# Kernel tuning notes

Measured on AMD Instinct MI355X. Metric: run time of the kernel, lower is better.

The kernel has to match this reference:

```python
"""Two-layer bidirectional hybrid encoder trunk (interleaved Griffin RG-LRU / axial-rotary GQA).

Layer i uses token mixer (i mod 2): 0 -> bidirectional RG-LRU recurrent block, 1 -> grouped-query
attention with per-head RMS-normalised q/k and 2-D axial rotary positions. Every layer is
pre-RMSNorm token mixer + residual, then pre-RMSNorm squared-ReLU MLP + residual; one final RMSNorm.

Inputs:  x (BATCH, SEQ, D_MODEL) float32 plus per-layer parameters (stacked on a leading layer axis).
Output:  (BATCH, SEQ, D_MODEL).
"""
import math
import jax, jax.numpy as jnp
from jax import lax

D_MODEL = 1024
BATCH = 16
SEQ = 2048
DEPTH = 2

GRID_W = 64
LRU_WIDTH = D_MODEL
LRU_BLOCKS = 8
LRU_BW = LRU_WIDTH // LRU_BLOCKS
CONV_W = 4
CONV_PAD = (2, 1)
RG_C = 8.0
HEAD_DIM = 128
N_HEADS = D_MODEL // HEAD_DIM
N_KV_HEADS = 2
GROUP = N_HEADS // N_KV_HEADS
Q_BLOCK = 128
ROPE_THETA = 10000.0
AXIS_FREQS = HEAD_DIM // 4
D_FF = 4 * D_MODEL
EPS = 1e-6
N_RG = (DEPTH + 1) // 2
N_AT = DEPTH // 2


def rms_norm(x, g):
    xf = x.astype(jnp.float32)
    y = xf * lax.rsqrt(jnp.mean(xf * xf, axis=-1, keepdims=True) + EPS)
    return (y * g.astype(jnp.float32)).astype(x.dtype)


def rglru_direction(x, w_a, b_a, w_x, b_x, lam, reverse):
    B, L, C = x.shape
    xb = x.reshape(B, L, LRU_BLOCKS, LRU_BW)
    r = jax.nn.sigmoid((jnp.einsum('blhi,hij->blhj', xb, w_a).reshape(B, L, C) + b_a).astype(jnp.float32))
    i = jax.nn.sigmoid((jnp.einsum('blhi,hij->blhj', xb, w_x).reshape(B, L, C) + b_x).astype(jnp.float32))
    log_a = -RG_C * r * jax.nn.softplus(-lam.astype(jnp.float32))
    a = jnp.exp(log_a)
    mult = jnp.sqrt(-jnp.expm1(2.0 * log_a))
    u = mult * (i * x.astype(jnp.float32))

    def combine(p, q):
        a1, b1 = p
        a2, b2 = q
        return a1 * a2, a2 * b1 + b2

    _, h = lax.associative_scan(combine, (a, u), axis=1, reverse=reverse)
    return h.astype(x.dtype)


def rglru_block(h, w_in, conv_w, conv_b, w_a, b_a, w_x, b_x, lam, w_out):
    z = h @ w_in
    gate, rec = jnp.split(z, 2, axis=-1)
    gate = jax.nn.gelu(gate)
    rec = lax.conv_general_dilated(rec, conv_w, window_strides=(1,), padding=[CONV_PAD],
                                   dimension_numbers=('NWC', 'WIO', 'NWC'),
                                   feature_group_count=LRU_WIDTH) + conv_b
    y = (rglru_direction(rec, w_a[0], b_a[0], w_x[0], b_x[0], lam[0], False)
         + rglru_direction(rec, w_a[1], b_a[1], w_x[1], b_x[1], lam[1], True))
    return (y * gate) @ w_out


def axial_rope_tables(L):
    rows = L // GRID_W
    row = jnp.repeat(jnp.arange(rows, dtype=jnp.float32), GRID_W)
    col = jnp.tile(jnp.arange(GRID_W, dtype=jnp.float32), rows)
    inv = ROPE_THETA ** (-jnp.arange(AXIS_FREQS, dtype=jnp.float32) / AXIS_FREQS)
    ang_r = row[:, None] * inv
    ang_c = col[:, None] * inv
    return (jnp.cos(ang_r)[:, None, :], jnp.sin(ang_r)[:, None, :],
            jnp.cos(ang_c)[:, None, :], jnp.sin(ang_c)[:, None, :])


def rope_half(x, cos, sin):
    x1, x2 = jnp.split(x, 2, axis=-1)
    return jnp.concatenate([x1 * cos - x2 * sin, x2 * cos + x1 * sin], axis=-1)


def apply_axial_rope(x, tabs):
    cr, sr, cc, sc = tabs
    xf = x.astype(jnp.float32)
    xr, xc = jnp.split(xf, 2, axis=-1)
    return jnp.concatenate([rope_half(xr, cr, sr), rope_half(xc, cc, sc)], axis=-1).astype(x.dtype)


def attention_block(h, w_qkv, q_g, k_g, w_o):
    B, L, _ = h.shape
    qkv = h @ w_qkv
    q, k, v = jnp.split(qkv, [N_HEADS * HEAD_DIM, (N_HEADS + N_KV_HEADS) * HEAD_DIM], axis=-1)
    q = rms_norm(q.reshape(B, L, N_HEADS, HEAD_DIM), q_g)
    k = rms_norm(k.reshape(B, L, N_KV_HEADS, HEAD_DIM), k_g)
    v = v.reshape(B, L, N_KV_HEADS, HEAD_DIM)
    tabs = axial_rope_tables(L)
    q = apply_axial_rope(q, tabs)
    k = apply_axial_rope(k, tabs)
    nb = L // Q_BLOCK
    qb = q.reshape(B, nb, Q_BLOCK, N_KV_HEADS, GROUP, HEAD_DIM).transpose(1, 0, 2, 3, 4, 5)
    scale = 1.0 / math.sqrt(HEAD_DIM)

    def attend(qblk):
        s = jnp.einsum('bqkgd,bskd->bkgqs', qblk, k).astype(jnp.float32) * scale
        p = jax.nn.softmax(s, axis=-1).astype(v.dtype)
        return jnp.einsum('bkgqs,bskd->bqkgd', p, v)

    o = lax.map(attend, qb)
    o = o.transpose(1, 0, 2, 3, 4, 5).reshape(B, L, N_HEADS * HEAD_DIM)
    return o @ w_o


def sq_relu_mlp(h, w_up, w_down):
    u = jax.nn.relu(h @ w_up)
    return (u * u) @ w_down


def setup_inputs(seed: int = 0) -> dict:
    key = jax.random.key(seed)
    ks = jax.random.split(key, 24)
    f32 = jnp.float32
    nrm = lambda k, shape, fan_in: jax.random.normal(k, shape, f32) * (fan_in ** -0.5)
    gain = lambda k, shape: 1.0 + 0.02 * jax.random.normal(k, shape, f32)
    small = lambda k, shape: 0.01 * jax.random.normal(k, shape, f32)
    u = jax.random.uniform(ks[10], (N_RG, 2, LRU_WIDTH), f32, 0.9, 0.999)
    s = u ** (1.0 / RG_C)
    lam = jnp.log(s) - jnp.log1p(-s)
    return {
        "x": jax.random.normal(ks[0], (BATCH, SEQ, D_MODEL), f32),
        "norm_mix_g": gain(ks[1], (DEPTH, D_MODEL)),
        "norm_mlp_g": gain(ks[2], (DEPTH, D_MODEL)),
        "rg_w_in": nrm(ks[3], (N_RG, D_MODEL, 2 * LRU_WIDTH), D_MODEL),
        "rg_conv_w": nrm(ks[4], (N_RG, CONV_W, 1, LRU_WIDTH), CONV_W),
        "rg_conv_b": small(ks[5], (N_RG, LRU_WIDTH)),
        "rg_w_a": nrm(ks[6], (N_RG, 2, LRU_BLOCKS, LRU_BW, LRU_BW), LRU_BW),
        "rg_b_a": small(ks[7], (N_RG, 2, LRU_WIDTH)),
        "rg_w_x": nrm(ks[8], (N_RG, 2, LRU_BLOCKS, LRU_BW, LRU_BW), LRU_BW),
        "rg_b_x": small(ks[9], (N_RG, 2, LRU_WIDTH)),
        "rg_lam": lam,
        "rg_w_out": nrm(ks[11], (N_RG, LRU_WIDTH, D_MODEL), LRU_WIDTH),
        "at_w_qkv": nrm(ks[12], (N_AT, D_MODEL, (N_HEADS + 2 * N_KV_HEADS) * HEAD_DIM), D_MODEL),
        "at_q_g": gain(ks[13], (N_AT, HEAD_DIM)),
        "at_k_g": gain(ks[14], (N_AT, HEAD_DIM)),
        "at_w_o": nrm(ks[15], (N_AT, N_HEADS * HEAD_DIM, D_MODEL), N_HEADS * HEAD_DIM),
        "mlp_w_up": nrm(ks[16], (DEPTH, D_MODEL, D_FF), D_MODEL),
        "mlp_w_down": nrm(ks[17], (DEPTH, D_FF, D_MODEL), D_FF),
        "final_g": gain(ks[18], (D_MODEL,)),
    }


def reference(x, norm_mix_g, norm_mlp_g, rg_w_in, rg_conv_w, rg_conv_b, rg_w_a, rg_b_a,
              rg_w_x, rg_b_x, rg_lam, rg_w_out, at_w_qkv, at_q_g, at_k_g, at_w_o,
              mlp_w_up, mlp_w_down, final_g):
    for i in range(DEPTH):
        h = rms_norm(x, norm_mix_g[i])
        j = i // 2
        if i % 2 == 0:
            mix = rglru_block(h, rg_w_in[j], rg_conv_w[j], rg_conv_b[j], rg_w_a[j], rg_b_a[j],
                              rg_w_x[j], rg_b_x[j], rg_lam[j], rg_w_out[j])
        else:
            mix = attention_block(h, at_w_qkv[j], at_q_g[j], at_k_g[j], at_w_o[j])
        x = x + mix
        x = x + sq_relu_mlp(rms_norm(x, norm_mlp_g[i]), mlp_w_up[i], mlp_w_down[i])
    return rms_norm(x, final_g)
```

## Files before the change

### kernel.hip

```cpp
#include <hip/hip_runtime.h>
#include <hip/hip_cooperative_groups.h>
#include <cstdio>
#include <cstdint>
namespace cg = cooperative_groups;

#ifndef ONE_LAUNCH
#define ONE_LAUNCH 1
#endif

#define LAS __attribute__((address_space(3)))
typedef unsigned short bf16_t;
typedef short bf16x8 __attribute__((ext_vector_type(8)));
typedef short s16x4 __attribute__((ext_vector_type(4)));
typedef float f32x4 __attribute__((ext_vector_type(4)));
typedef float f32x2 __attribute__((ext_vector_type(2)));
typedef float f32x16 __attribute__((ext_vector_type(16)));
typedef unsigned u32x4 __attribute__((ext_vector_type(4)));
typedef unsigned u32x2 __attribute__((ext_vector_type(2)));

constexpr int BATCH = 16, SEQ = 2048, DM = 1024, MTOK = BATCH * SEQ, DFF = 4096, NQKV = 1536, NKV = 256;
constexpr float EPS = 1e-6f;
constexpr int NTHREADS = 512, NWAVES = 8;
constexpr int LDS_MAIN = 131072;
constexpr int LDS_RS = LDS_MAIN + 16;
constexpr int LDS_BYTES = LDS_RS + 2048;

constexpr size_t MiB = 1024 * 1024;
constexpr size_t WS_WIN = 0, WS_WOUT = 4 * MiB, WS_WQKV = 6 * MiB, WS_WO = 9 * MiB, WS_WUP0 = 11 * MiB, WS_WUP1 = 19 * MiB,
                 WS_WDN0 = 27 * MiB, WS_WDN1 = 35 * MiB, WS_WG = 43 * MiB, WS_PART = 44 * MiB, WS_BAR = 46 * MiB, WS_HN = 48 * MiB, WS_U = 112 * MiB;
constexpr size_t WS_GATE = WS_U, WS_RECPRE = WS_U + 64 * MiB, WS_Y = WS_U + 128 * MiB, WS_HF = WS_U + 192 * MiB, WS_HB = WS_U + 256 * MiB;
constexpr size_t WS_Q = WS_U, WS_K = WS_U + 64 * MiB, WS_V = WS_U + 80 * MiB;
constexpr size_t WS_END = WS_U + 320 * MiB;

struct P {
    const float* in[19];
    float* out;
    unsigned char* ws;
    int ph_lo, ph_hi;
};
enum { I_X = 0, I_GMIX, I_GMLP, I_WIN, I_CONVW, I_CONVB, I_WA, I_BA, I_WX, I_BX, I_LAM, I_WOUT, I_WQKV, I_QG, I_KG, I_WO, I_WUP, I_WDN, I_FG };

__device__ __forceinline__ int ltid(int wv) { int t = wv * 64 + (int)__builtin_amdgcn_mbcnt_hi(~0u, __builtin_amdgcn_mbcnt_lo(~0u, 0u)); asm volatile("" : "+v"(t)); return t; }
__device__ __forceinline__ int lbid() { int b = blockIdx.x; asm volatile("" : "+s"(b)); return b; }
__device__ __forceinline__ unsigned pk2(float lo, float hi) { unsigned r; asm("v_cvt_pk_bf16_f32 %0, %1, %2" : "=v"(r) : "v"(lo), "v"(hi)); return r; }
__device__ __forceinline__ float bflo(unsigned w) { return __uint_as_float(w << 16); }
__device__ __forceinline__ float bfhi(unsigned w) { return __uint_as_float(w & 0xffff0000u); }
__device__ __forceinline__ float wave_sum(float v) {
#pragma unroll
    for (int o = 1; o < 64; o <<= 1) v += __shfl_xor(v, o);
    return v;
}
__device__ __forceinline__ float fsigmoid(float z) { return __builtin_amdgcn_rcpf(1.0f + __builtin_amdgcn_exp2f(-1.4426950408889634f * z)); }

namespace pg8 {
constexpr int BM = 256, BK = 64, HALF = 128, HTB = HALF * BK * 2, STAGE_BYTES = 8 * HTB, NXCD = 8, WGM = 8;
__host__ __device__ __forceinline__ int lds_byte(int r, int c) { const int st = (r >> 4) * 2 + (c >> 5), rr = r & 15, cc = c & 31, ob = rr * 64 + cc * 2; return st * 1024 + (ob ^ (((ob >> 9) & 1) << 5)); }
__host__ __device__ __forceinline__ void stage_rc(int b, int& R, int& C) { const int st = b / 1024, sb = b % 1024, swz = sb ^ (((sb >> 9) & 1) << 5); R = (st >> 1) * 16 + swz / 64; C = (st & 1) * 32 + (swz % 64) / 2; }
__host__ __device__ __forceinline__ int perm32(int rho) { const int n = rho >> 4, i = rho & 15; return 8 * (i >> 2) + 4 * n + (i & 3); }
struct Unit { int pm, pn; };
struct Gemm { const bf16_t* A; const bf16_t* Bt; int M, N, K; };
struct StaticOrder {
    int nM, nN, nwg, G, c;
    __device__ void init(int M, int N, int G_, int c_) { nM = M / BM; nN = N / BM; nwg = nM * nN; G = G_; c = c_; }
    __device__ bool next(int i, Unit& u) const {
        const long L = (long)i * G + c; if (L >= nwg) return false;
        int wgid = (int)L; { const int q = nwg / NXCD, r = nwg % NXCD, xcd = wgid % NXCD, off = wgid / NXCD; wgid = (xcd < r ? xcd * (q + 1) : r * (q + 1) + (xcd - r) * q) + off; }
        const int nig = WGM * nN, gid = wgid / nig, fm = gid * WGM, gsz = (nM - fm) < WGM ? (nM - fm) : WGM;
        u.pm = fm + ((wgid % nig) % gsz); u.pn = (wgid % nig) / gsz; return true;
    }
};

__device__ __forceinline__ void row_scales_load(const float* part, int row0, int fq, f32x4 (&t)[2][4]);
__device__ __forceinline__ void row_scales_reduce(const f32x4 (&t)[2][4], float (&rs)[2][4]);
template <class Epi>
__device__ __forceinline__ void gemm_phase(LAS unsigned char* lds, const Gemm g, const StaticOrder& S, const Epi& E, int wv) {
    const int tid = ltid(wv), wid = __builtin_amdgcn_readfirstlane(tid >> 6), lane = tid & 63, wr = wid >> 2, wc = wid & 3, fr = lane & 15, fq = lane >> 4;
    const int K = g.K, nt = K / BK;
    unsigned voffA[2], voffB[2];
#pragma unroll
    for (int i = 0; i < 2; ++i) { int R, C; stage_rc(tid * 16 + i * 8192, R, C); const int Rb = Epi::PERM ? ((R & ~31) + perm32(R & 31)) : R;
        voffA[i] = (unsigned)(R * K + C) * 2u; voffB[i] = (unsigned)(Rb * K + C) * 2u; }
    const size_t kstep = (size_t)(BK * 2);
    const size_t hstep = (size_t)HALF * K * 2;
    const size_t tstep = 2 * hstep;
    const unsigned ldsw = (unsigned)wid * 1024u;
    const int aoff = lds_byte(wr * 64 + fr, fq * 8), boff = lds_byte(wc * 32 + fr, fq * 8);
#define PG8_SA(b, h) (((b) * 2 + (h)) * HTB)
#define PG8_SB(b, h) ((4 + (b) * 2 + (h)) * HTB)
#define PG8_STAGE(bufoff, gbase, voff) do { _Pragma("unroll") for (int _i = 0; _i < 2; ++_i) \
        __builtin_amdgcn_global_load_lds((const unsigned*)((const char*)(gbase) + (voff)[_i]), (LAS unsigned*)(lds + (bufoff) + ldsw + _i * 8192), 16, 0, 0); } while (0)
#define PG8_LDA(dst, b, h) do { _Pragma("unroll") for (int m = 0; m < 4; ++m) _Pragma("unroll") for (int k = 0; k < 2; ++k) dst[m][k] = *(const LAS bf16x8*)(lds + PG8_SA(b, h) + aoff + m * 2048 + k * 1024); } while (0)
#define PG8_LDB(dst, b, h) do { _Pragma("unroll") for (int n = 0; n < 2; ++n) _Pragma("unroll") for (int k = 0; k < 2; ++k) dst[n][k] = *(const LAS bf16x8*)(lds + PG8_SB(b, h) + boff + n * 2048 + k * 1024); } while (0)
#define PG8_MMA(ai, bj, At, Bt) do { __builtin_amdgcn_s_setprio(1); _Pragma("unroll") for (int m = 0; m < 4; ++m) _Pragma("unroll") for (int n = 0; n < 2; ++n) _Pragma("unroll") for (int k = 0; k < 2; ++k) \
        acc[ai][bj][m][n] = __builtin_amdgcn_mfma_f32_16x16x32_bf16(Bt[n][k], At[m][k], acc[ai][bj][m][n], 0, 0, 0); __builtin_amdgcn_s_setprio(0); } while (0)
#define PG8_WAIT_V(n) asm volatile("s_waitcnt vmcnt(" #n ")" ::: "memory")
#define PG8_WAIT_L(n) asm volatile("s_waitcnt lgkmcnt(" #n ")" ::: "memory")
#define PG8_BAR __builtin_amdgcn_s_barrier()
#define PG8_SCHED __builtin_amdgcn_sched_barrier(0)
    Unit cur, nxt; int ui = 0;
    if (!S.next(0, cur)) return;
    f32x4 acc[2][2][4][2];
#pragma unroll
    for (int a = 0; a < 2; ++a)
#pragma unroll
        for (int b = 0; b < 2; ++b)
#pragma unroll
            for (int m = 0; m < 4; ++m)
#pragma unroll
                for (int n = 0; n < 2; ++n) acc[a][b][m][n] = (f32x4){0.f, 0.f, 0.f, 0.f};
    bf16x8 At[4][2], B0[2][2], B1[2][2];
    const char* cA = (const char*)g.A + (size_t)cur.pm * tstep; const char* cB = (const char*)g.Bt + (size_t)cur.pn * tstep;
    LAS float* rsl = (LAS float*)(lds + LDS_RS);
#define PG8_RS_LOAD(pm_, ta, tb) do { const float* _pp = E.part + ((size_t)(pm_) * BM + wid * 32 + (lane >> 1)) * 16 + (lane & 1) * 8; ta = *(const f32x4*)_pp; tb = *(const f32x4*)(_pp + 4); } while (0)
#define PG8_RS_PUBLISH(ta, tb, par) do { float _ss = ((ta[0] + ta[1]) + (ta[2] + ta[3])) + ((tb[0] + tb[1]) + (tb[2] + tb[3])); _ss += __shfl_xor(_ss, 1); \
        if (!(lane & 1)) rsl[(par) * 256 + wid * 32 + (lane >> 1)] = rsqrtf(_ss * (1.f / DM) + EPS); } while (0)
    f32x4 ta0, tb0; if constexpr (Epi::ROWSCALE) PG8_RS_LOAD(cur.pm, ta0, tb0);
    PG8_STAGE(PG8_SB(0, 0), cB, voffB); PG8_STAGE(PG8_SA(0, 0), cA, voffA); PG8_STAGE(PG8_SB(0, 1), cB + hstep, voffB); PG8_STAGE(PG8_SA(0, 1), cA + hstep, voffA);
    if (wr == 1) PG8_BAR;
    PG8_WAIT_V(4); PG8_BAR;
    PG8_STAGE(PG8_SB(1, 0), cB + kstep, voffB); PG8_STAGE(PG8_SA(1, 0), cA + kstep, voffA); PG8_STAGE(PG8_SB(1, 1), cB + hstep + kstep, voffB);
    PG8_WAIT_V(6); PG8_BAR;
    if constexpr (Epi::ROWSCALE) PG8_RS_PUBLISH(ta0, tb0, 0);
    for (;;) {
        const bool has_next = S.next(ui + 1, nxt);
        const char* nA = has_next ? (const char*)g.A + (size_t)nxt.pm * tstep : cA; const char* nB = has_next ? (const char*)g.Bt + (size_t)nxt.pn * tstep : cB;
        for (int t = 0; t < nt; t += 2) {
            const bool last = (t == nt - 2);
            const char* a1 = cA + (size_t)(t + 1) * kstep;
            const char* a2 = last ? nA : cA + (size_t)(t + 2) * kstep; const char* b2 = last ? nB : cB + (size_t)(t + 2) * kstep;
            const char* a3 = a2 + kstep; const char* b3 = b2 + kstep;
            PG8_LDB(B0, 0, 0); PG8_SCHED; PG8_LDA(At, 0, 0); PG8_STAGE(PG8_SA(1, 1), a1 + hstep, voffA);
            PG8_WAIT_L(8); PG8_BAR; PG8_WAIT_L(0); PG8_MMA(0, 0, At, B0); PG8_BAR; PG8_SCHED;
            PG8_LDB(B1, 0, 1); PG8_STAGE(PG8_SB(0, 0), b2, voffB);
            PG8_BAR; PG8_WAIT_L(0); PG8_MMA(0, 1, At, B1); PG8_BAR;
            PG8_LDA(At, 0, 1); PG8_STAGE(PG8_SA(0, 0), a2, voffA);
            PG8_BAR; PG8_WAIT_L(0); PG8_MMA(1, 0, At, B0); PG8_BAR; PG8_SCHED;
            PG8_STAGE(PG8_SB(0, 1), b2 + hstep, voffB);
            PG8_WAIT_V(6); PG8_BAR; PG8_MMA(1, 1, At, B1); PG8_BAR;
            PG8_LDB(B0, 1, 0); PG8_SCHED; PG8_LDA(At, 1, 0); PG8_STAGE(PG8_SA(0, 1), a2 + hstep, voffA);
            PG8_WAIT_L(8); PG8_BAR; PG8_WAIT_L(0); PG8_MMA(0, 0, At, B0); PG8_BAR; PG8_SCHED;
            PG8_LDB(B1, 1, 1); PG8_STAGE(PG8_SB(1, 0), b3, voffB);
            PG8_BAR; PG8_WAIT_L(0); PG8_MMA(0, 1, At, B1); PG8_BAR;
            PG8_LDA(At, 1, 1); PG8_STAGE(PG8_SA(1, 0), a3, voffA);
            PG8_BAR; PG8_WAIT_L(0); PG8_MMA(1, 0, At, B0); PG8_BAR; PG8_SCHED;
            PG8_STAGE(PG8_SB(1, 1), b3 + hstep, voffB);
            PG8_WAIT_V(6); PG8_BAR; PG8_MMA(1, 1, At, B1); PG8_BAR;
        }
// ... 31 lines not shown
__device__ __forceinline__ float gelu_tanh(float x) {
    const float y = 1.5957691216057308f * (x + 0.044715f * x * x * x);
    return x * fsigmoid(y);
}
template <int MODE> __device__ __forceinline__ void store8(bf16_t* p, f32x4 v0, f32x4 v1, float rs) {
    f32x2 a = {v0[0], v0[1]}, b = {v0[2], v0[3]}, c = {v1[0], v1[1]}, d = {v1[2], v1[3]};
    a = a * rs; b = b * rs; c = c * rs; d = d * rs;
    if (MODE == 1) {
        a.x = gelu_tanh(a.x); a.y = gelu_tanh(a.y); b.x = gelu_tanh(b.x); b.y = gelu_tanh(b.y); c.x = gelu_tanh(c.x); c.y = gelu_tanh(c.y); d.x = gelu_tanh(d.x); d.y = gelu_tanh(d.y);
    }
    if (MODE == 2) {
        const f32x2 z = {0.f, 0.f};
        a = __builtin_elementwise_max(a, z); b = __builtin_elementwise_max(b, z); c = __builtin_elementwise_max(c, z); d = __builtin_elementwise_max(d, z);
        a = a * a; b = b * b; c = c * c; d = d * d;
    }
    u32x4 w; w.x = pk2(a.x, a.y); w.y = pk2(b.x, b.y); w.z = pk2(c.x, c.y); w.w = pk2(d.x, d.y);
    *(u32x4*)p = w;
}
__device__ __forceinline__ float row_rs(const float* part, int row) {
    const f32x4* pp = (const f32x4*)(part + (size_t)row * 16); const f32x4 a = pp[0], b = pp[1], c = pp[2], d = pp[3];
    const float ss = ((a[0] + a[1]) + (a[2] + a[3])) + ((b[0] + b[1]) + (b[2] + b[3])) + ((c[0] + c[1]) + (c[2] + c[3])) + ((d[0] + d[1]) + (d[2] + d[3]));
    return rsqrtf(ss * (1.f / DM) + EPS);
}
__device__ __forceinline__ void row_scales_load(const float* part, int row0, int fq, f32x4 (&t)[2][4]) {
#pragma unroll
    for (int ai = 0; ai < 2; ++ai)
#pragma unroll
        for (int m = 0; m < 4; ++m) t[ai][m] = *(const f32x4*)(part + (size_t)(row0 + ai * HALF + m * 16) * 16 + fq * 4);
}
__device__ __forceinline__ void row_scales_reduce(const f32x4 (&t)[2][4], float (&rs)[2][4]) {
#pragma unroll
    for (int ai = 0; ai < 2; ++ai)
#pragma unroll
        for (int m = 0; m < 4; ++m) { float ss = (t[ai][m][0] + t[ai][m][1]) + (t[ai][m][2] + t[ai][m][3]); ss += __shfl_xor(ss, 16); ss += __shfl_xor(ss, 32); rs[ai][m] = rsqrtf(ss * (1.f / DM) + EPS); }
}
struct EpiWin {
    static constexpr bool PERM = true, ROWSCALE = true;
    bf16_t* gate; bf16_t* rec; const float* part;
    __device__ __forceinline__ void operator()(const f32x4 (&acc)[2][2][4][2], const Unit& u, int wr, int wc, int fr, int fq, const LAS float* rsl) const {
        const int row0 = u.pm * BM + wr * 64 + fr; const bool isg = u.pn < 4; bf16_t* base = isg ? gate : rec;
        const int col0 = (u.pn & 3) * BM + wc * 32 + 8 * fq;
#pragma unroll
        for (int ai = 0; ai < 2; ++ai)
#pragma unroll
            for (int m = 0; m < 4; ++m) { bf16_t* rowp = base + (size_t)(row0 + ai * HALF + m * 16) * DM + col0; const float rs = rsl[ai * HALF + wr * 64 + m * 16 + fr];
#pragma unroll
                for (int bj = 0; bj < 2; ++bj) { if (isg) store8<1>(rowp + bj * HALF, acc[ai][bj][m][0], acc[ai][bj][m][1], rs); else store8<0>(rowp + bj * HALF, acc[ai][bj][m][0], acc[ai][bj][m][1], rs); } }
    }
};
struct EpiRelu2 {
    static constexpr bool PERM = true, ROWSCALE = true;
    bf16_t* U; const float* part;
    __device__ __forceinline__ void operator()(const f32x4 (&acc)[2][2][4][2], const Unit& u, int wr, int wc, int fr, int fq, const LAS float* rsl) const {
        const int row0 = u.pm * BM + wr * 64 + fr; const int col0 = u.pn * BM + wc * 32 + 8 * fq;
#pragma unroll
        for (int ai = 0; ai < 2; ++ai)
#pragma unroll
            for (int m = 0; m < 4; ++m) { const int row = row0 + ai * HALF + m * 16; bf16_t* rowp = U + (size_t)row * DFF + col0;
                const float rs = rsl[ai * HALF + wr * 64 + m * 16 + fr];
#pragma unroll
                for (int bj = 0; bj < 2; ++bj) store8<2>(rowp + bj * HALF, acc[ai][bj][m][0], acc[ai][bj][m][1], rs); }
    }
};
struct EpiQKV {
    static constexpr bool PERM = true, ROWSCALE = true;
    unsigned char* ws; const float* part;
    __device__ __forceinline__ void operator()(const f32x4 (&acc)[2][2][4][2], const Unit& u, int wr, int wc, int fr, int fq, const LAS float* rsl) const {
// ... 4 lines not shown
        for (int ai = 0; ai < 2; ++ai)
#pragma unroll
            for (int m = 0; m < 4; ++m) { const int row = row0 + ai * HALF + m * 16; bf16_t* rowp = base + (size_t)row * ldc + col0;
                const float rs = rsl[ai * HALF + wr * 64 + m * 16 + fr];
#pragma unroll
                for (int bj = 0; bj < 2; ++bj) store8<0>(rowp + bj * HALF, acc[ai][bj][m][0], acc[ai][bj][m][1], rs); }
    }
};
struct EpiResid {
    static constexpr bool PERM = true, ROWSCALE = false;
    bf16_t* xb; float* part; int stats;
    __device__ __forceinline__ void operator()(const f32x4 (&acc)[2][2][4][2], const Unit& u, int wr, int wc, int fr, int fq, const LAS float* rsl) const {
        const int row0 = u.pm * BM + wr * 64 + fr, col0 = u.pn * BM + wc * 32 + 8 * fq;
        u32x4 bsa[2][4][2];
#pragma unroll
        for (int ai = 0; ai < 2; ++ai)
#pragma unroll
            for (int m = 0; m < 4; ++m)
#pragma unroll
                for (int bj = 0; bj < 2; ++bj) bsa[ai][m][bj] = *(const u32x4*)(xb + (size_t)(row0 + ai * HALF + m * 16) * DM + col0 + bj * HALF);
        asm volatile("" ::: "memory");
#pragma unroll
        for (int ai = 0; ai < 2; ++ai)
#pragma unroll
            for (int m = 0; m < 4; ++m) { const int row = row0 + ai * HALF + m * 16; bf16_t* rowp = xb + (size_t)row * DM + col0;
                float ss = 0.f;
#pragma unroll
                for (int bj = 0; bj < 2; ++bj) { const u32x4 b = bsa[ai][m][bj]; const f32x4 a0 = acc[ai][bj][m][0], a1 = acc[ai][bj][m][1];
                    const float v0 = bflo(b.x) + a0[0], v1 = bfhi(b.x) + a0[1], v2 = bflo(b.y) + a0[2], v3 = bfhi(b.y) + a0[3];
                    const float v4 = bflo(b.z) + a1[0], v5 = bfhi(b.z) + a1[1], v6 = bflo(b.w) + a1[2], v7 = bfhi(b.w) + a1[3];
                    ss += ((v0 * v0 + v1 * v1) + (v2 * v2 + v3 * v3)) + ((v4 * v4 + v5 * v5) + (v6 * v6 + v7 * v7));
                    u32x4 w; w.x = pk2(v0, v1); w.y = pk2(v2, v3); w.z = pk2(v4, v5); w.w = pk2(v6, v7);
                    *(u32x4*)(rowp + bj * HALF) = w; }
                if (stats) { ss += __shfl_xor(ss, 16); ss += __shfl_xor(ss, 32); if (fq == 0) part[(size_t)row * 16 + u.pn * 4 + wc] = ss; } }
    }
};
}

__device__ __forceinline__ void transpose_item(const float* W, int K, int N, bf16_t* WT, int row_off, LAS float* scr, int item, int lane, const float* gk = nullptr) {
    const int nblk = N / 32, kb = item / nblk, nb = item % nblk, k0 = 64 * kb, n0 = 32 * nb;
    float tv[32];
#pragma unroll
    for (int i = 0; i < 32; ++i) tv[i] = W[(size_t)(k0 + 2 * i + (lane >> 5)) * N + n0 + (lane & 31)];
#pragma unroll
    for (int i = 0; i < 32; ++i) scr[(2 * i + (lane >> 5)) * 33 + (lane & 31)] = tv[i];
    asm volatile("s_waitcnt lgkmcnt(0)" ::: "memory");
    const int c = lane & 7;
#pragma unroll
    for (int j = 0; j < 4; ++j) { const int n = (lane >> 3) + 8 * j; const LAS float* s = scr + (8 * c) * 33 + n;
        f32x4 g0 = (f32x4){1.f, 1.f, 1.f, 1.f}, g1 = g0; if (gk) { g0 = *(const f32x4*)(gk + k0 + 8 * c); g1 = *(const f32x4*)(gk + k0 + 8 * c + 4); }
        u32x4 o; o.x = pk2(s[0 * 33] * g0[0], s[1 * 33] * g0[1]); o.y = pk2(s[2 * 33] * g0[2], s[3 * 33] * g0[3]); o.z = pk2(s[4 * 33] * g1[0], s[5 * 33] * g1[1]); o.w = pk2(s[6 * 33] * g1[2], s[7 * 33] * g1[3]);
        *(u32x4*)(WT + (size_t)(row_off + n0 + n) * K + k0 + 8 * c) = o; }
    asm volatile("s_waitcnt lgkmcnt(0)" ::: "memory");
}
__device__ __forceinline__ void norm_rows_bf16(const float* src, const float* g, bf16_t* dst, int gw, int ngw, int lane) {
    f32x4 gv[4];
#pragma unroll
    for (int j = 0; j < 4; ++j) gv[j] = *((const f32x4*)g + lane + 64 * j);
    for (int m = gw; m < MTOK; m += ngw) {
        const f32x4* xr = (const f32x4*)(src + (size_t)m * DM) + lane;
        f32x4 v[4]; float s = 0.f;
#pragma unroll
        for (int j = 0; j < 4; ++j) { v[j] = xr[64 * j]; s += (v[j].x * v[j].x + v[j].y * v[j].y) + (v[j].z * v[j].z + v[j].w * v[j].w); }
        const float rs = rsqrtf(wave_sum(s) * (1.f / DM) + EPS);
        u32x2* o8 = (u32x2*)(dst + (size_t)m * DM) + lane;
#pragma unroll
        for (int j = 0; j < 4; ++j) { u32x2 w; w.x = pk2(v[j].x * rs * gv[j].x, v[j].y * rs * gv[j].y); w.y = pk2(v[j].z * rs * gv[j].z, v[j].w * rs * gv[j].w); o8[64 * j] = w; }
// ... 327 lines not shown
                    const u32x4 q = ph[tt], g = gt[tt];
                    w.x = pk2((f0[0] + bflo(q.x)) * bflo(g.x), (f0[1] + bfhi(q.x)) * bfhi(g.x)); w.y = pk2((f0[2] + bflo(q.y)) * bflo(g.y), (f0[3] + bfhi(q.y)) * bfhi(g.y));
                    w.z = pk2((f1[0] + bflo(q.z)) * bflo(g.z), (f1[1] + bfhi(q.z)) * bfhi(g.z)); w.w = pk2((f1[2] + bflo(q.w)) * bflo(g.w), (f1[3] + bfhi(q.w)) * bfhi(g.w));
                    *(u32x4*)(Y + o) = w; }
            }
            if (wc_on) { wconv_store(wt, wcv); widx += ngw;
            }
        }
#undef LRU_DMA_ROWS
    }
    for (; widx < WC_END; widx += ngw) { const WcItem wt2 = wconv_decode(p, widx, lane); float v[8]; wconv_load(wt2, v); wconv_store(wt2, v); }
}
__device__ __forceinline__ void ycomb_phase(const P& p, int wv) {
    const u32x4* HF = (const u32x4*)(p.ws + WS_HF); const u32x4* HB = (const u32x4*)(p.ws + WS_HB); const u32x4* GT = (const u32x4*)(p.ws + WS_GATE);
    u32x4* Y = (u32x4*)(p.ws + WS_Y);
    const size_t n = (size_t)MTOK * DM / 8, stride = (size_t)gridDim.x * NTHREADS;
    for (size_t i = (size_t)lbid() * NTHREADS + ltid(wv); i < n; i += 4 * stride) {
        u32x4 f[4], k[4], g[4];
#pragma unroll
        for (int u = 0; u < 4; ++u) { const size_t ii = i + u * stride; if (ii < n) { f[u] = HF[ii]; k[u] = HB[ii]; g[u] = GT[ii]; } }
#pragma unroll
        for (int u = 0; u < 4; ++u) { const size_t ii = i + u * stride; if (ii < n) { u32x4 w;
#pragma unroll
            for (int e = 0; e < 4; ++e) w[e] = pk2((bflo(f[u][e]) + bflo(k[u][e])) * bflo(g[u][e]), (bfhi(f[u][e]) + bfhi(k[u][e])) * bfhi(g[u][e]));
            Y[ii] = w; } }
    }
}

__device__ __forceinline__ u32x4 rope_chunk(u32x4 w, const float (&g)[8], const float (&cs)[8], const float (&sn)[8]) {
    float v[8] = {bflo(w.x), bfhi(w.x), bflo(w.y), bfhi(w.y), bflo(w.z), bfhi(w.z), bflo(w.w), bfhi(w.w)};
    float ss = 0.f;
#pragma unroll
    for (int e = 0; e < 8; ++e) ss += v[e] * v[e];
    ss += __shfl_xor(ss, 1); ss += __shfl_xor(ss, 2); ss += __shfl_xor(ss, 4); ss += __shfl_xor(ss, 8);
    const float rs = rsqrtf(ss * (1.f / 128.f) + EPS);
    float o[8];
#pragma unroll
    for (int e = 0; e < 8; ++e) { const float y = v[e] * rs * g[e]; const float py = __shfl_xor(y, 4); o[e] = y * cs[e] + py * sn[e]; }
    u32x4 r; r.x = pk2(o[0], o[1]); r.y = pk2(o[2], o[3]); r.z = pk2(o[4], o[5]); r.w = pk2(o[6], o[7]);
    return r;
}
__device__ __forceinline__ void rope_phase(const P& p, int wave, int lane, bool dry) {
    bf16_t* Q = (bf16_t*)(p.ws + WS_Q); bf16_t* Kb = (bf16_t*)(p.ws + WS_K);
    bf16_t* Qo = dry ? (bf16_t*)(p.ws + WS_HB) : Q; bf16_t* Ko = dry ? (bf16_t*)(p.ws + WS_HB) : Kb;
    const int gw = lbid() * NWAVES + wave, ngw = gridDim.x * NWAVES;
    const int j = lane & 15, hs = lane >> 4;
    float gq[8], gk[8], inv[8];
#pragma unroll
    for (int e = 0; e < 8; ++e) { gq[e] = p.in[I_QG][8 * j + e]; gk[e] = p.in[I_KG][8 * j + e]; inv[e] = exp2f(-(float)(8 * (j & 3) + e) * (13.287712379549449f / 32.f)) * 0.15915494309189535f; }
    const float sgn = (j & 4) ? 1.f : -1.f;
    for (int tk = 2 * gw; tk < MTOK; tk += 2 * ngw) {
        u32x4 qa[2], qb[2], kk[2];
#pragma unroll
        for (int u = 0; u < 2; ++u) { const size_t tok = tk + u;
            qa[u] = *(const u32x4*)(Q + tok * DM + hs * 128 + j * 8); qb[u] = *(const u32x4*)(Q + tok * DM + 512 + hs * 128 + j * 8);
            kk[u] = *(const u32x4*)(Kb + tok * NKV + (hs & 1) * 128 + j * 8); }
#pragma unroll
        for (int u = 0; u < 2; ++u) { const size_t tok = tk + u; const int t = (int)tok & (SEQ - 1);
            const float pos = (float)(j < 8 ? (t >> 6) : (t & 63));
            float cs[8], sn[8];
#pragma unroll
            for (int e = 0; e < 8; ++e) { const float a = pos * inv[e]; cs[e] = __builtin_amdgcn_cosf(a); sn[e] = sgn * __builtin_amdgcn_sinf(a); }
            const u32x4 ra = rope_chunk(qa[u], gq, cs, sn), rb = rope_chunk(qb[u], gq, cs, sn), rk = rope_chunk(kk[u], gk, cs, sn);
            *(u32x4*)(Qo + tok * DM + hs * 128 + j * 8) = ra; *(u32x4*)(Qo + tok * DM + 512 + hs * 128 + j * 8) = rb;
            if (hs < 2) *(u32x4*)(Ko + tok * NKV + hs * 128 + j * 8) = rk; }
    }
}

__device__ __forceinline__ void rope_tile(bf16_t* base, int ld, int tok0, const float* g, int wave, int lane) {
    const int j = lane & 15, hs = lane >> 4, rr = hs >> 1, hh = hs & 1;
    float g8[8], inv[8];
// ... 47 lines not shown
    u32x4 w = {r0[0], r1[0], r0[1], r1[1]}; OUT = *reinterpret_cast<bf16x8*>(&w); } while (0)
    PK4(p0, 0, pa0); PK4(p0, 8, pa1); PK4(p1, 0, pa2); PK4(p1, 8, pa3);
#undef PK4
}
__device__ __forceinline__ void qkt(f32x16& p0, f32x16& p1, const bf16_t* Ks, const bf16x8* qr, int r32, int hi) {
    p0 = f32x16{}; p1 = f32x16{};
    for (int d0 = 0; d0 < 8; ++d0) { int cb = (d0 * 16 + hi * 8) * 2;
        bf16x8 b0 = *reinterpret_cast<const bf16x8*>((const char*)Ks + KSWZ(r32, cb));
        bf16x8 b1 = *reinterpret_cast<const bf16x8*>((const char*)Ks + KSWZ(32 + r32, cb));
        p0 = __builtin_amdgcn_mfma_f32_32x32x16_bf16(b0, qr[d0], p0, 0, 0, 0);
        p1 = __builtin_amdgcn_mfma_f32_32x32x16_bf16(b1, qr[d0], p1, 0, 0, 0); }
}
__device__ __forceinline__ int v_st(int k, int c) { const int kk = (k & ~0xC) | ((k & 4) << 1) | ((k & 8) >> 1); return ((kk >> 3) * 4 + (c >> 5)) * 512 + ((kk & 7) * 32 + (c & 31)) * 2; }
__device__ __forceinline__ int v_rd_base(int lane) { return ((lane & 3) << 3) | (((lane >> 2) & 3) << 6) | (((lane >> 4) & 1) << 5) | (((lane >> 5) & 1) << 8); }
constexpr int v_rd_off(int d0, int ks, int half) { return d0 * 512 + ks * 4096 + half * 2048; }
template <int OFF> __device__ __forceinline__ s16x4 tr_read(int vb) {
    s16x4 r; asm volatile("ds_read_b64_tr_b16 %0, %1 offset:%2" : "=&v"(r) : "v"(vb), "i"(OFF) : "memory"); return r;
}
template <int D0> __device__ __forceinline__ void pv_one(f32x16& od, int vb, bf16x8 pa0, bf16x8 pa1, bf16x8 pa2, bf16x8 pa3) {
    const s16x4 l0 = tr_read<v_rd_off(D0, 0, 0)>(vb), h0 = tr_read<v_rd_off(D0, 0, 1)>(vb), l1 = tr_read<v_rd_off(D0, 1, 0)>(vb), h1 = tr_read<v_rd_off(D0, 1, 1)>(vb);
    const s16x4 l2 = tr_read<v_rd_off(D0, 2, 0)>(vb), h2 = tr_read<v_rd_off(D0, 2, 1)>(vb), l3 = tr_read<v_rd_off(D0, 3, 0)>(vb), h3 = tr_read<v_rd_off(D0, 3, 1)>(vb);
    asm volatile("s_waitcnt lgkmcnt(0)" ::: "memory"); SBAR();
#define PK(L, H) (bf16x8){L[0], L[1], L[2], L[3], H[0], H[1], H[2], H[3]}
    od = __builtin_amdgcn_mfma_f32_32x32x16_bf16(pa0, PK(l0, h0), od, 0, 0, 0);
    od = __builtin_amdgcn_mfma_f32_32x32x16_bf16(pa1, PK(l1, h1), od, 0, 0, 0);
    od = __builtin_amdgcn_mfma_f32_32x32x16_bf16(pa2, PK(l2, h2), od, 0, 0, 0);
    od = __builtin_amdgcn_mfma_f32_32x32x16_bf16(pa3, PK(l3, h3), od, 0, 0, 0);
#undef PK
}
__device__ __forceinline__ void pv_d0(f32x16* o, int vb, bf16x8 pa0, bf16x8 pa1, bf16x8 pa2, bf16x8 pa3) {
    pv_one<0>(o[0], vb, pa0, pa1, pa2, pa3); pv_one<1>(o[1], vb, pa0, pa1, pa2, pa3); pv_one<2>(o[2], vb, pa0, pa1, pa2, pa3); pv_one<3>(o[3], vb, pa0, pa1, pa2, pa3);
}
__device__ __forceinline__ void attn_dense_body(const bf16_t* Qb, const bf16_t* __restrict__ Kh, const bf16_t* __restrict__ Vh,
                                                bf16_t* Ob, int seq, char* lds, int wv) {
    const int tid = ltid(wv), wid = tid >> 6, lane = tid & 63, r32 = lane & 31, hi = lane >> 5;
    bf16_t* V_lds = (bf16_t*)lds; bf16_t* K_lds = (bf16_t*)(lds + 2 * SHM_V);
    float* ws = (float*)(lds + 2 * SHM_V + 2 * SHM_K) + wid * 64; float* li_l = ws; float* al_l = ws + 32;
    float m_reg = -1e30f, l_reg = 0; f32x16 o[4] = {}; bf16x8 qr[8];
    const bf16_t* Qw = Qb + (long)(wid * QBLK + r32) * LDQ + hi * 8;
#pragma unroll
    for (int d0 = 0; d0 < 8; ++d0) qr[d0] = *reinterpret_cast<const bf16x8*>(Qw + d0 * 16);
    const int sr = tid >> 4, sc = (tid & 15) * 8, vst0 = v_st(sr, sc), vst1 = v_st(32 + sr, sc);
    const int vb0 = (int)(uintptr_t)V_lds + v_rd_base(lane);
    struct { bf16x8 vs0, vs1, ks0, ks1; } sr_[2];
#define LD8(p) (*reinterpret_cast<const bf16x8*>(p))
#define SLOAD(i, k0) do { sr_[i].vs0 = LD8(&Vh[(long)((k0) + sr) * LDK + sc]); sr_[i].vs1 = LD8(&Vh[(long)((k0) + 32 + sr) * LDK + sc]); \
    sr_[i].ks0 = LD8(&Kh[(long)((k0) + sr) * LDK + sc]); sr_[i].ks1 = LD8(&Kh[(long)((k0) + 32 + sr) * LDK + sc]); } while (0)
#define SWRITE(b, i) do { *(bf16x8*)((char*)V_lds + (b) * SHM_V + vst0) = sr_[i].vs0;          \
    *(bf16x8*)((char*)V_lds + (b) * SHM_V + vst1) = sr_[i].vs1; int kc = sc * 2;               \
    *(bf16x8*)((char*)K_lds + (b) * SHM_K + KSWZ(sr, kc)) = sr_[i].ks0;                       \
    *(bf16x8*)((char*)K_lds + (b) * SHM_K + KSWZ(32 + sr, kc)) = sr_[i].ks1; } while (0)
#define SWAIT() asm volatile("s_waitcnt vmcnt(4)" ::: "memory")
#define RESC(a) do { if (__any((a) < 1.f)) { if (hi == 0) al_l[r32] = (a); asm volatile("s_waitcnt lgkmcnt(0)" ::: "memory"); \
    for (int d = 0; d < 4; ++d) for (int r = 0; r < 16; ++r) o[d][r] *= al_l[crow(r, hi)]; } } while (0)
    f32x16 pA0, pA1, pB0, pB1; float mnA, mnB, alA, alB; bf16x8 pa0, pa1, pa2, pa3; const int NT = seq / KVBLK;
    constexpr int SE = 0, SO = 1;
    SLOAD(SE, 0); asm volatile("s_waitcnt vmcnt(0)" ::: "memory"); SWRITE(0, SE); __syncthreads();
    qkt(pA0, pA1, K_lds, qr, r32, hi); partialSM(pA0, pA1, m_reg, mnA, alA);
    SLOAD(SO, KVBLK); if (2 < NT) SLOAD(SE, 2 * KVBLK);
    SWAIT(); SWRITE(1, SO); __syncthreads();
    for (int j = 1; j + 1 < NT; j += 2) {
        SBAR(); qkt(pB0, pB1, (bf16_t*)((char*)K_lds + SHM_K), qr, r32, hi);
        finishSM(pA0, pA1, alA, l_reg, pa0, pa1, pa2, pa3); SBAR();
        SLOAD(SO, (j + 2) * KVBLK); SBAR();
        pv_d0(o, vb0, pa0, pa1, pa2, pa3); partialSM(pB0, pB1, m_reg, mnB, alB);
        __syncthreads(); SWAIT(); SWRITE(0, SE);
        RESC(alB); __syncthreads();
        SBAR(); qkt(pA0, pA1, K_lds, qr, r32, hi);
        finishSM(pB0, pB1, alB, l_reg, pa0, pa1, pa2, pa3); SBAR();
        if (j + 3 < NT) SLOAD(SE, (j + 3) * KVBLK); SBAR();
        pv_d0(o, vb0 + (int)SHM_V, pa0, pa1, pa2, pa3); partialSM(pA0, pA1, m_reg, mnA, alA);
        __syncthreads(); SWAIT(); SWRITE(1, SO);
        RESC(alA); __syncthreads();
    }
    SBAR(); qkt(pB0, pB1, (bf16_t*)((char*)K_lds + SHM_K), qr, r32, hi);
    finishSM(pA0, pA1, alA, l_reg, pa0, pa1, pa2, pa3); SBAR();
    pv_d0(o, vb0, pa0, pa1, pa2, pa3); partialSM(pB0, pB1, m_reg, mnB, alB);
    __syncthreads(); RESC(alB);
    finishSM(pB0, pB1, alB, l_reg, pa0, pa1, pa2, pa3); SBAR();
    pv_d0(o, vb0 + (int)SHM_V, pa0, pa1, pa2, pa3);
    if (hi == 0) li_l[r32] = l_reg; asm volatile("s_waitcnt lgkmcnt(0)" ::: "memory");
    float rli[16];
#pragma unroll
    for (int r = 0; r < 16; ++r) rli[r] = __builtin_amdgcn_rcpf(li_l[crow(r, hi)]);
    bf16_t* Ow = Ob + (long)(wid * QBLK) * LDO;
    const int odd = lane & 1;
#pragma unroll
    for (int r = 0; r < 16; r += 2) {
#pragma unroll
        for (int d0 = 0; d0 < 4; ++d0) {
            const float m0 = o[d0][r] * rli[r], m1 = o[d0][r + 1] * rli[r + 1];
            const float snd = odd ? m0 : m1;
            const float rcv = __shfl_xor(snd, 1);
            const unsigned w = odd ? cvtpk(rcv, m1) : cvtpk(m0, rcv);
            const int orow = crow(odd ? r + 1 : r, hi);
            *(unsigned*)(Ow + (long)orow * LDO + d0 * 32 + (r32 & ~1)) = w;
        }
    }
#undef LD8
#undef SLOAD
#undef SWRITE
#undef SWAIT
#undef RESC
}
}

__device__ __forceinline__ void attn_phase(const P& p, char* lds, bool dry, int wv) {
    const bf16_t* Q = (const bf16_t*)(p.ws + WS_Q); const bf16_t* Kb = (const bf16_t*)(p.ws + WS_K); const bf16_t* Vb = (const bf16_t*)(p.ws + WS_V);
    bf16_t* O = (bf16_t*)(p.ws + (dry ? WS_HB : WS_Q));
    const int G = gridDim.x, bx = lbid();
    const int vcu = (G % 8 == 0) ? (bx % 8) * (G / 8) + bx / 8 : bx;
    for (int it = vcu; it < BATCH * 8 * 8; it += G) {
        const int grp = it >> 5, within = it & 31, b = grp >> 1, kvh = grp & 1, h = kvh * 4 + (within >> 3), qb = within & 7;
        __syncthreads();
        attn::attn_dense_body(Q + ((size_t)(b * SEQ + qb * 256)) * DM + h * 128, Kb + (size_t)b * SEQ * NKV + kvh * 128, Vb + (size_t)b * SEQ * NKV + kvh * 128,
                              O + ((size_t)(b * SEQ + qb * 256)) * DM + h * 128, SEQ, lds, wv);
    }
    __syncthreads();
}

constexpr int NPHASE = 14;
#ifndef ONLY
#define ONLY -1
#endif
#ifndef ENMASK
#define ENMASK 0x3fff
#endif
#ifndef REPMASK
#define REPMASK 0
#endif
#define EN(k) ((ONLY < 0 || ONLY == (k)) && ((ENMASK >> (k)) & 1))
typedef const __attribute__((address_space(4))) P* KP;
__device__ __forceinline__ P load_params() {
#if defined(__HIP_DEVICE_COMPILE__)
    KP kp = (KP)__builtin_amdgcn_kernarg_segment_ptr();
    asm volatile("" : "+s"(kp));
    return *kp;
#else
    return P{};
#endif
}
__global__ void __launch_bounds__(NTHREADS) mega(P parg) {
    extern __shared__ __attribute__((aligned(16))) unsigned char shm[];
    LAS unsigned char* lds = (LAS unsigned char*)shm;
    cg::grid_group grid = cg::this_grid();
    const int ph_lo = parg.ph_lo, ph_hi = parg.ph_hi;
    const int wv0 = __builtin_amdgcn_readfirstlane((int)threadIdx.x >> 6);
    if (ph_hi - ph_lo > 1) {
        volatile LAS unsigned* st = (volatile LAS unsigned*)(lds + LDS_MAIN);
// ... 1 lines not shown
        __syncthreads();
        (void)xcd_barrier_post((unsigned*)(load_params().ws + WS_BAR), st);
    }
    int nseam = 0;
    for (int ph2 = 2 * ph_lo; ph2 < 2 * ph_hi; ++ph2) {
        const int ph = ph2 >> 1; const bool dry = (ph2 & 1);
        if (ph == 8 || ph == 3) continue;
        if ((ph2 & 1) && !((REPMASK >> ph) & 1)) continue;
#define WL() const int tid = ltid(wv0), wave = __builtin_amdgcn_readfirstlane(tid >> 6), lane = tid & 63; (void)lane; (void)wave
#define GW() const int gw = lbid() * NWAVES + wave, ngw = gridDim.x * NWAVES
        switch (ph) {
        case 0: if (EN(0)) { const P p = load_params(); WL(); prep_phase(p, lds, wave, lane); } break;
        case 1: if (EN(1)) { const P p = load_params(); unsigned char* ws = p.ws;
                  pg8::Gemm g{(const bf16_t*)(ws + WS_HN), (const bf16_t*)(ws + WS_WIN), MTOK, 2 * DM, DM}; pg8::StaticOrder S; S.init(MTOK, 2 * DM, gridDim.x, lbid());
                  pg8::EpiWin E{(bf16_t*)(ws + WS_GATE), (bf16_t*)(ws + WS_RECPRE), (const float*)(ws + WS_PART)}; pg8::gemm_phase(lds, g, S, E, wv0); } break;
        case 2: if (EN(2)) { const P p = load_params(); lru_phase(p, lds, wv0); } break;
        case 3: if (EN(3)) { const P p = load_params(); ycomb_phase(p, wv0); } break;
        case 4: case 6: case 10: case 12: if (EN(4)) {
            const P p = load_params(); unsigned char* ws = p.ws;
            const bf16_t* A = (const bf16_t*)(ws + (ph == 4 ? WS_Y : (ph == 10 ? WS_Q : WS_U)));
            const bf16_t* Bt = (const bf16_t*)(ws + (ph == 4 ? WS_WOUT : ph == 6 ? WS_WDN0 : ph == 10 ? WS_WO : WS_WDN1));
            const int K = (ph == 6 || ph == 12) ? DFF : DM;
            pg8::Gemm g{A, Bt, MTOK, DM, K}; pg8::StaticOrder S; S.init(MTOK, DM, gridDim.x, lbid());
            pg8::EpiResid E{(bf16_t*)(ws + (dry ? WS_HB : WS_HN)), (float*)(ws + (dry ? WS_HB : WS_PART)), ph != 12}; pg8::gemm_phase(lds, g, S, E, wv0); } break;
        case 5: case 11: if (EN(5)) {
            const P p = load_params(); unsigned char* ws = p.ws;
            pg8::Gemm g{(const bf16_t*)(ws + WS_HN), (const bf16_t*)(ws + (ph == 5 ? WS_WUP0 : WS_WUP1)), MTOK, DFF, DM}; pg8::StaticOrder S; S.init(MTOK, DFF, gridDim.x, lbid());
            pg8::EpiRelu2 E{(bf16_t*)(ws + WS_U), (const float*)(ws + WS_PART)}; pg8::gemm_phase(lds, g, S, E, wv0); } break;
        case 7: if (EN(7)) { const P p = load_params(); unsigned char* ws = p.ws;
                  pg8::Gemm g{(const bf16_t*)(ws + WS_HN), (const bf16_t*)(ws + WS_WQKV), MTOK, NQKV, DM}; pg8::StaticOrder S; S.init(MTOK, NQKV, gridDim.x, lbid());
                  pg8::EpiQKV E{ws, (const float*)(ws + WS_PART)}; pg8::gemm_phase(lds, g, S, E, wv0);
                  asm volatile("s_waitcnt vmcnt(0)" ::: "memory"); __syncthreads(); __builtin_amdgcn_fence(__ATOMIC_ACQUIRE, "agent"); asm volatile("s_waitcnt vmcnt(0)" ::: "memory");
                  pg8::Unit u; WL();
                  for (int i = 0; S.next(i, u); ++i) { if (u.pn < 4) rope_tile((bf16_t*)(ws + WS_Q) + (size_t)u.pm * 256 * DM + u.pn * 256, DM, u.pm * 256, p.in[I_QG], wave, lane);
                      else if (u.pn == 4) rope_tile((bf16_t*)(ws + WS_K) + (size_t)u.pm * 256 * NKV, NKV, u.pm * 256, p.in[I_KG], wave, lane); } } break;
        case 8: if (EN(8)) { const P p = load_params(); WL(); rope_phase(p, wave, lane, dry); } break;
        case 9: if (EN(9)) { const P p = load_params(); attn_phase(p, (char*)shm, dry, wv0); } break;
        case 13: if (EN(13)) { const P p = load_params(); WL(); GW(); final_norm_rows((const bf16_t*)(p.ws + WS_HN), p.in[I_FG], p.out, gw, ngw, lane); } break;
        default: break;
        }
        if ((((ph2 & 1) == 0) && ((REPMASK >> ph) & 1)) || ph + 1 < ph_hi) { if (ph_hi < 0) grid.sync();   { XcdBarrier xb2; xb2.bar = (unsigned*)(load_params().ws + WS_BAR); xb2.x = xb_xcc_id(); xb2.st = (volatile LAS unsigned*)(lds + LDS_MAIN); xcd_barrier(xb2, wv0); } ++nseam; }
    }
}

extern "C" void kernel_launch(void* const* d_in, const int* in_sizes, int n_in, void* d_out, int out_size, void* d_ws, size_t ws_size, hipStream_t stream) {
    static int grid = 0;
    if (grid == 0) {
        if (n_in != 19 || out_size != MTOK * DM || ws_size < WS_END) { fprintf(stderr, "kernel_launch: unexpected shapes n_in %d out %d ws %zu\n", n_in, out_size, ws_size); grid = -1; return; }
        int dev = 0, cus = 0, per_cu = 0;
        hipGetDevice(&dev);
        hipDeviceGetAttribute(&cus, hipDeviceAttributeMultiprocessorCount, dev);
        if (hipFuncSetAttribute((const void*)mega, hipFuncAttributeMaxDynamicSharedMemorySize, LDS_BYTES) != hipSuccess) { fprintf(stderr, "kernel_launch: hipFuncSetAttribute failed\n"); grid = -1; return; }
        hipOccupancyMaxActiveBlocksPerMultiprocessor(&per_cu, (const void*)mega, NTHREADS, LDS_BYTES);
        if (per_cu < 1) per_cu = 1;
        grid = cus * per_cu;
        (void)hipGetLastError();
    }
    if (grid < 0) return;
    P p{};
    for (int i = 0; i < 19; ++i) p.in[i] = (const float*)d_in[i];
    p.out = (float*)d_out; p.ws = (unsigned char*)d_ws;
#if ONE_LAUNCH
    p.ph_lo = 0; p.ph_hi = NPHASE;
    if (hipMemsetAsync((char*)d_ws + WS_BAR, 0, XCD_BAR_WORDS * 4, stream) != hipSuccess) { fprintf(stderr, "kernel_launch: memset of the barrier words failed\n"); return; }
    void* args[] = {&p};
    hipError_t e = hipLaunchCooperativeKernel((const void*)mega, dim3(grid), dim3(NTHREADS), args, LDS_BYTES, stream);
    if (e != hipSuccess) fprintf(stderr, "cooperative launch failed: %s (grid %d)\n", hipGetErrorString(e), grid);
#else
// ... 7 lines not shown
```

Baseline: 1.933 ms.

## Fuse Q RMS-norm and axial rotary into attention Q load; use DPP swizzle reductions

Q's per-head RMS normalisation and 2-D axial rotary embedding now happen in registers inside the attention kernel right after Q is loaded. This removes the separate rope_tile pass over Q in the QKV phase, which read and rewrote Q through memory; only K is still roped there. Rotary sin/cos are recomputed per query head inside attention, adding ALU work in exchange for the saved traffic. Lane shuffles are also replaced by ds_swizzle and permlane32_swap reductions to cut cross-lane cost.

```diff
diff --git a/kernel.hip b/kernel.hip
--- a/kernel.hip
+++ b/kernel.hip
@@ -45,10 +45,11 @@
 __device__ __forceinline__ unsigned pk2(float lo, float hi) { unsigned r; asm("v_cvt_pk_bf16_f32 %0, %1, %2" : "=v"(r) : "v"(lo), "v"(hi)); return r; }
 __device__ __forceinline__ float bflo(unsigned w) { return __uint_as_float(w << 16); }
 __device__ __forceinline__ float bfhi(unsigned w) { return __uint_as_float(w & 0xffff0000u); }
+template <int K> __device__ __forceinline__ float lane_xor(float v) { return __int_as_float(__builtin_amdgcn_ds_swizzle(__float_as_int(v), (K << 10) | 0x1f)); }
+__device__ __forceinline__ float sum_xor32(float v) { auto rr = __builtin_amdgcn_permlane32_swap(__float_as_uint(v), __float_as_uint(v), false, false); return __uint_as_float(rr[0]) + __uint_as_float(rr[1]); }
 __device__ __forceinline__ float wave_sum(float v) {
-#pragma unroll
-    for (int o = 1; o < 64; o <<= 1) v += __shfl_xor(v, o);
-    return v;
+    v += lane_xor<1>(v); v += lane_xor<2>(v); v += lane_xor<4>(v); v += lane_xor<8>(v); v += lane_xor<16>(v);
+    return sum_xor32(v);
 }
 __device__ __forceinline__ float fsigmoid(float z) { return __builtin_amdgcn_rcpf(1.0f + __builtin_amdgcn_exp2f(-1.4426950408889634f * z)); }
 
@@ -112,7 +113,7 @@
     const char* cA = (const char*)g.A + (size_t)cur.pm * tstep; const char* cB = (const char*)g.Bt + (size_t)cur.pn * tstep;
     LAS float* rsl = (LAS float*)(lds + LDS_RS);
 #define PG8_RS_LOAD(pm_, ta, tb) do { const float* _pp = E.part + ((size_t)(pm_) * BM + wid * 32 + (lane >> 1)) * 16 + (lane & 1) * 8; ta = *(const f32x4*)_pp; tb = *(const f32x4*)(_pp + 4); } while (0)
-#define PG8_RS_PUBLISH(ta, tb, par) do { float _ss = ((ta[0] + ta[1]) + (ta[2] + ta[3])) + ((tb[0] + tb[1]) + (tb[2] + tb[3])); _ss += __shfl_xor(_ss, 1); \
+#define PG8_RS_PUBLISH(ta, tb, par) do { float _ss = ((ta[0] + ta[1]) + (ta[2] + ta[3])) + ((tb[0] + tb[1]) + (tb[2] + tb[3])); _ss += lane_xor<1>(_ss); \
         if (!(lane & 1)) rsl[(par) * 256 + wid * 32 + (lane >> 1)] = rsqrtf(_ss * (1.f / DM) + EPS); } while (0)
     f32x4 ta0, tb0; if constexpr (Epi::ROWSCALE) PG8_RS_LOAD(cur.pm, ta0, tb0);
     PG8_STAGE(PG8_SB(0, 0), cB, voffB); PG8_STAGE(PG8_SA(0, 0), cA, voffA); PG8_STAGE(PG8_SB(0, 1), cB + hstep, voffB); PG8_STAGE(PG8_SA(0, 1), cA + hstep, voffA);
@@ -210,7 +211,7 @@
 #pragma unroll
     for (int ai = 0; ai < 2; ++ai)
 #pragma unroll
-        for (int m = 0; m < 4; ++m) { float ss = (t[ai][m][0] + t[ai][m][1]) + (t[ai][m][2] + t[ai][m][3]); ss += __shfl_xor(ss, 16); ss += __shfl_xor(ss, 32); rs[ai][m] = rsqrtf(ss * (1.f / DM) + EPS); }
+        for (int m = 0; m < 4; ++m) { float ss = (t[ai][m][0] + t[ai][m][1]) + (t[ai][m][2] + t[ai][m][3]); ss += lane_xor<16>(ss); ss = sum_xor32(ss); rs[ai][m] = rsqrtf(ss * (1.f / DM) + EPS); }
 }
 struct EpiWin {
     static constexpr bool PERM = true, ROWSCALE = true;
@@ -281,7 +282,7 @@
                     ss += ((v0 * v0 + v1 * v1) + (v2 * v2 + v3 * v3)) + ((v4 * v4 + v5 * v5) + (v6 * v6 + v7 * v7));
                     u32x4 w; w.x = pk2(v0, v1); w.y = pk2(v2, v3); w.z = pk2(v4, v5); w.w = pk2(v6, v7);
                     *(u32x4*)(rowp + bj * HALF) = w; }
-                if (stats) { ss += __shfl_xor(ss, 16); ss += __shfl_xor(ss, 32); if (fq == 0) part[(size_t)row * 16 + u.pn * 4 + wc] = ss; } }
+                if (stats) { ss += lane_xor<16>(ss); ss = sum_xor32(ss); if (fq == 0) part[(size_t)row * 16 + u.pn * 4 + wc] = ss; } }
     }
 };
 }
@@ -675,11 +676,11 @@
     float ss = 0.f;
 #pragma unroll
     for (int e = 0; e < 8; ++e) ss += v[e] * v[e];
-    ss += __shfl_xor(ss, 1); ss += __shfl_xor(ss, 2); ss += __shfl_xor(ss, 4); ss += __shfl_xor(ss, 8);
+    ss += lane_xor<1>(ss); ss += lane_xor<2>(ss); ss += lane_xor<4>(ss); ss += lane_xor<8>(ss);
     const float rs = rsqrtf(ss * (1.f / 128.f) + EPS);
     float o[8];
 #pragma unroll
-    for (int e = 0; e < 8; ++e) { const float y = v[e] * rs * g[e]; const float py = __shfl_xor(y, 4); o[e] = y * cs[e] + py * sn[e]; }
+    for (int e = 0; e < 8; ++e) { const float y = v[e] * rs * g[e]; const float py = lane_xor<4>(y); o[e] = y * cs[e] + py * sn[e]; }
     u32x4 r; r.x = pk2(o[0], o[1]); r.y = pk2(o[2], o[3]); r.z = pk2(o[4], o[5]); r.w = pk2(o[6], o[7]);
     return r;
 }
@@ -793,7 +794,7 @@
     pv_one<0>(o[0], vb, pa0, pa1, pa2, pa3); pv_one<1>(o[1], vb, pa0, pa1, pa2, pa3); pv_one<2>(o[2], vb, pa0, pa1, pa2, pa3); pv_one<3>(o[3], vb, pa0, pa1, pa2, pa3);
 }
 __device__ __forceinline__ void attn_dense_body(const bf16_t* Qb, const bf16_t* __restrict__ Kh, const bf16_t* __restrict__ Vh,
-                                                bf16_t* Ob, int seq, char* lds, int wv) {
+                                                bf16_t* Ob, int seq, char* lds, int wv, const float* qg, int t0) {
     const int tid = ltid(wv), wid = tid >> 6, lane = tid & 63, r32 = lane & 31, hi = lane >> 5;
     bf16_t* V_lds = (bf16_t*)lds; bf16_t* K_lds = (bf16_t*)(lds + 2 * SHM_V);
     float* ws = (float*)(lds + 2 * SHM_V + 2 * SHM_K) + wid * 64; float* li_l = ws; float* al_l = ws + 32;
@@ -801,6 +802,40 @@
     const bf16_t* Qw = Qb + (long)(wid * QBLK + r32) * LDQ + hi * 8;
 #pragma unroll
     for (int d0 = 0; d0 < 8; ++d0) qr[d0] = *reinterpret_cast<const bf16x8*>(Qw + d0 * 16);
+    {
+        float ss = 0.f;
+#pragma unroll
+        for (int d0 = 0; d0 < 8; ++d0) { const u32x4 w = *reinterpret_cast<const u32x4*>(&qr[d0]);
+#pragma unroll
+            for (int e = 0; e < 4; ++e) { const float lo = bflo(w[e]), hi_ = bfhi(w[e]); ss += lo * lo + hi_ * hi_; } }
+        ss = sum_xor32(ss);
+        const float rs = rsqrtf(ss * (1.f / 128.f) + EPS);
+        const int t = t0 + wid * QBLK + r32;
+#pragma unroll
+        for (int a = 0; a < 2; ++a) {
+            const float pos = (float)(a ? (t & 63) : (t >> 6));
+#pragma unroll
+            for (int j = 0; j < 2; ++j) {
+                const int c1 = 4 * a + j, c2 = c1 + 2;
+                const u32x4 w1 = *reinterpret_cast<const u32x4*>(&qr[c1]), w2 = *reinterpret_cast<const u32x4*>(&qr[c2]);
+                const f32x4 g1a = *(const f32x4*)(qg + c1 * 16 + hi * 8), g1b = *(const f32x4*)(qg + c1 * 16 + hi * 8 + 4), g2a = *(const f32x4*)(qg + c2 * 16 + hi * 8), g2b = *(const f32x4*)(qg + c2 * 16 + hi * 8 + 4);
+                float o1[8], o2[8];
+#pragma unroll
+                for (int e = 0; e < 8; ++e) {
+                    const float x1 = (e & 1) ? bfhi(w1[e >> 1]) : bflo(w1[e >> 1]), x2 = (e & 1) ? bfhi(w2[e >> 1]) : bflo(w2[e >> 1]);
+                    const float g1 = e < 4 ? g1a[e & 3] : g1b[e & 3], g2 = e < 4 ? g2a[e & 3] : g2b[e & 3];
+                    const float ang = pos * (exp2f(-(float)(j * 16 + hi * 8 + e) * (13.287712379549449f / 32.f)) * 0.15915494309189535f);
+                    const float cs = __builtin_amdgcn_cosf(ang), sn = __builtin_amdgcn_sinf(ang);
+                    const float y1 = x1 * rs * g1, y2 = x2 * rs * g2;
+                    o1[e] = y1 * cs - y2 * sn; o2[e] = y2 * cs + y1 * sn;
+                }
+                u32x4 p1, p2;
+#pragma unroll
+                for (int e = 0; e < 4; ++e) { p1[e] = cvtpk(o1[2 * e], o1[2 * e + 1]); p2[e] = cvtpk(o2[2 * e], o2[2 * e + 1]); }
+                qr[c1] = *reinterpret_cast<const bf16x8*>(&p1); qr[c2] = *reinterpret_cast<const bf16x8*>(&p2);
+            }
+        }
+    }
     const int sr = tid >> 4, sc = (tid & 15) * 8, vst0 = v_st(sr, sc), vst1 = v_st(32 + sr, sc);
     const int vb0 = (int)(uintptr_t)V_lds + v_rd_base(lane);
     struct { bf16x8 vs0, vs1, ks0, ks1; } sr_[2];
@@ -852,7 +887,7 @@
         for (int d0 = 0; d0 < 4; ++d0) {
             const float m0 = o[d0][r] * rli[r], m1 = o[d0][r + 1] * rli[r + 1];
             const float snd = odd ? m0 : m1;
-            const float rcv = __shfl_xor(snd, 1);
+            const float rcv = lane_xor<1>(snd);
             const unsigned w = odd ? cvtpk(rcv, m1) : cvtpk(m0, rcv);
             const int orow = crow(odd ? r + 1 : r, hi);
             *(unsigned*)(Ow + (long)orow * LDO + d0 * 32 + (r32 & ~1)) = w;
@@ -875,7 +910,7 @@
         const int grp = it >> 5, within = it & 31, b = grp >> 1, kvh = grp & 1, h = kvh * 4 + (within >> 3), qb = within & 7;
         __syncthreads();
         attn::attn_dense_body(Q + ((size_t)(b * SEQ + qb * 256)) * DM + h * 128, Kb + (size_t)b * SEQ * NKV + kvh * 128, Vb + (size_t)b * SEQ * NKV + kvh * 128,
-                              O + ((size_t)(b * SEQ + qb * 256)) * DM + h * 128, SEQ, lds, wv);
+                              O + ((size_t)(b * SEQ + qb * 256)) * DM + h * 128, SEQ, lds, wv, p.in[I_QG], qb * 256);
     }
     __syncthreads();
 }
@@ -943,8 +978,8 @@
                   pg8::EpiQKV E{ws, (const float*)(ws + WS_PART)}; pg8::gemm_phase(lds, g, S, E, wv0);
                   asm volatile("s_waitcnt vmcnt(0)" ::: "memory"); __syncthreads(); __builtin_amdgcn_fence(__ATOMIC_ACQUIRE, "agent"); asm volatile("s_waitcnt vmcnt(0)" ::: "memory");
                   pg8::Unit u; WL();
-                  for (int i = 0; S.next(i, u); ++i) { if (u.pn < 4) rope_tile((bf16_t*)(ws + WS_Q) + (size_t)u.pm * 256 * DM + u.pn * 256, DM, u.pm * 256, p.in[I_QG], wave, lane);
-                      else if (u.pn == 4) rope_tile((bf16_t*)(ws + WS_K) + (size_t)u.pm * 256 * NKV, NKV, u.pm * 256, p.in[I_KG], wave, lane); } } break;
+                  for (int i = 0; S.next(i, u); ++i) { if (u.pn == 4)
+                          rope_tile((bf16_t*)(ws + WS_K) + (size_t)u.pm * 256 * NKV, NKV, u.pm * 256, p.in[I_KG], wave, lane); } } break;
         case 8: if (EN(8)) { const P p = load_params(); WL(); rope_phase(p, wave, lane, dry); } break;
         case 9: if (EN(9)) { const P p = load_params(); attn_phase(p, (char*)shm, dry, wv0); } break;
         case 13: if (EN(13)) { const P p = load_params(); WL(); GW(); final_norm_rows((const bf16_t*)(p.ws + WS_HN), p.in[I_FG], p.out, gw, ngw, lane); } break;
```

Result: no change. 1.908 ms, median of 2 (-1.3%).
